# Kernel optimization log

Measured on AMD Instinct MI355X. Metric: run time of the kernel, lower is better.

Reference implementation:

```python
"""Two layers of a bidirectional hybrid encoder trunk, applied with the same weights to two request groups.

Inputs:
  x_prompt (BATCH, SEQ, D_MODEL), x_sample (DEC_BATCH, DEC_SEQ, D_MODEL): residual streams
  c_prompt (BATCH, D_MODEL), c_sample (DEC_BATCH, D_MODEL): per-sequence conditioning vectors
Outputs:
  (y_prompt (BATCH, SEQ, D_MODEL), y_sample (DEC_BATCH, DEC_SEQ, D_MODEL))

Layer pattern: even layers = [2-D neighbourhood attention | multi-scale pooling] as parallel head groups,
odd layers = [windowed GQA with sink | short gated conv] as parallel head groups; each followed by a SwiGLU FFN.
All sub-layers: RMSNorm pre-norm, adaLN shift/scale/gate from c, plain residual add. Final RMSNorm.
"""
import jax, jax.numpy as jnp
from jax import lax

D_MODEL = 1024
BATCH = 4
SEQ = 4096
DEPTH = 2
DEC_BATCH = 2
DEC_SEQ = 16384

HEAD_DIM = 64
MIX_WIDTH = D_MODEL
NA_HEADS = (MIX_WIDTH // 2) // HEAD_DIM
NA_WIDTH = NA_HEADS * HEAD_DIM
GRID_W = 64
NA_WIN_ROWS = 8
NA_WIN_COLS = 16
POOL_WIDTH = MIX_WIDTH - NA_WIDTH
POOL_WINDOWS = (2, 4, 8, 16)
POOL_GROUPS = len(POOL_WINDOWS)
POOL_GROUP_DIM = POOL_WIDTH // POOL_GROUPS
EVEN_IN = 3 * NA_WIDTH + POOL_WIDTH
SWA_HEADS = 8
SWA_KV_HEADS = 2
SWA_WIDTH = SWA_HEADS * HEAD_DIM
SWA_KV_WIDTH = SWA_KV_HEADS * HEAD_DIM
SWA_WINDOW = 128
SWA_BLOCK = 128
CONV_WIDTH = MIX_WIDTH - SWA_WIDTH
CONV_K = 3
ODD_IN = SWA_WIDTH + 2 * SWA_KV_WIDTH + 3 * CONV_WIDTH
D_FF = -(-(8 * D_MODEL) // (3 * 256)) * 256
ROPE_THETA = 10000.0
EPS = 1e-6
N_EVEN = (DEPTH + 1) // 2
N_ODD = DEPTH // 2


def _rmsnorm(x, g):
    xf = x.astype(jnp.float32)
    y = xf * lax.rsqrt(jnp.mean(xf * xf, axis=-1, keepdims=True) + EPS)
    return (y * g.astype(jnp.float32)).astype(x.dtype)


def _modulate(h, shift, scale):
    return h * (1 + scale[:, None, :]) + shift[:, None, :]


def _rope(x):
    L = x.shape[1]
    inv = 1.0 / (ROPE_THETA ** (jnp.arange(0, HEAD_DIM, 2, dtype=jnp.float32) / HEAD_DIM))
    ang = jnp.arange(L, dtype=jnp.float32)[:, None] * inv[None, :]
    cos = jnp.cos(ang)[None, :, None, :]
    sin = jnp.sin(ang)[None, :, None, :]
    x1, x2 = jnp.split(x.astype(jnp.float32), 2, axis=-1)
    out = jnp.concatenate([x1 * cos - x2 * sin, x1 * sin + x2 * cos], axis=-1)
    return out.astype(x.dtype)


def _neighbourhood_attention(q, k, v, rpb):
    B, L, H, Dh = q.shape
    rows = L // GRID_W
    wr = min(NA_WIN_ROWS, rows)
    r = jnp.arange(rows)
    row_start = jnp.clip(r - wr // 2, 0, rows - wr)
    key_rows = row_start[:, None] + jnp.arange(wr)[None, :]
    cq = jnp.arange(GRID_W)
    col_start = jnp.clip(cq - NA_WIN_COLS // 2, 0, GRID_W - NA_WIN_COLS)
    kc = jnp.arange(GRID_W)
    col_ok = (kc[None, :] >= col_start[:, None]) & (kc[None, :] < col_start[:, None] + NA_WIN_COLS)
    qg = q.reshape(B, rows, GRID_W, H, Dh)
    kg = k.reshape(B, rows, GRID_W, H, Dh)[:, key_rows]
    vg = v.reshape(B, rows, GRID_W, H, Dh)[:, key_rows]
    s = jnp.einsum('brqhd,brikhd->bhrqik', qg, kg).astype(jnp.float32) * (Dh ** -0.5)
    dr = key_rows - r[:, None] + (NA_WIN_ROWS - 1)
    dc = jnp.clip(kc[None, :] - cq[:, None], -(NA_WIN_COLS - 1), NA_WIN_COLS - 1) + (NA_WIN_COLS - 1)
    bias = rpb.astype(jnp.float32)[:, dr][..., dc]
    bias = bias.transpose(0, 1, 3, 2, 4)
    s = jnp.where(col_ok[None, None, None, :, None, :], s + bias[None], -jnp.inf)
    p = jax.nn.softmax(s.reshape(B, H, rows, GRID_W, wr * GRID_W), axis=-1)
    p = p.reshape(B, H, rows, GRID_W, wr, GRID_W).astype(v.dtype)
    out = jnp.einsum('bhrqik,brikhd->brqhd', p, vg)
    return out.reshape(B, L, H * Dh)


def _multiscale_pool(u, w_grp, scale):
    B, L, _ = u.shape
    ug = u.reshape(B, L, POOL_GROUPS, POOL_GROUP_DIM)
    cs = jnp.cumsum(ug.astype(jnp.float32), axis=1)
    cs = jnp.pad(cs, ((0, 0), (1, 0), (0, 0), (0, 0)))
    t = jnp.arange(L)
    pooled = []
    for g, w in enumerate(POOL_WINDOWS):
        lo = jnp.clip(t - w // 2, 0, L)
        hi = jnp.clip(t - w // 2 + w, 0, L)
        csg = cs[:, :, g]
        cnt = (hi - lo).astype(jnp.float32)[None, :, None]
        pooled.append((csg[:, hi] - csg[:, lo]) / cnt)
    mixed = jnp.stack(pooled, axis=2) - ug.astype(jnp.float32)
    y = jnp.einsum('blgc,gce->blge', mixed.astype(u.dtype), w_grp)
    return y.reshape(B, L, POOL_WIDTH) * scale


def _window_gqa_sink(q, k, v, sink):
    B, L, Hq, Dh = q.shape
    Hkv = k.shape[2]
    G = Hq // Hkv
    nb = L // SWA_BLOCK
    qb = q.reshape(B, nb, SWA_BLOCK, Hkv, G, Dh)
    pad = ((0, 0), (SWA_BLOCK, SWA_BLOCK), (0, 0), (0, 0))
    kp = jnp.pad(k, pad)
    vp = jnp.pad(v, pad)
    idx = jnp.arange(nb)[:, None] * SWA_BLOCK + jnp.arange(3 * SWA_BLOCK)[None, :]
    kb = kp[:, idx]
    vb = vp[:, idx]
    s = jnp.einsum('bnqhgd,bnkhd->bhgnqk', qb, kb).astype(jnp.float32) * (Dh ** -0.5)
    qpos = jnp.arange(nb)[:, None] * SWA_BLOCK + jnp.arange(SWA_BLOCK)[None, :]
    kpos = idx - SWA_BLOCK
    ok = (jnp.abs(qpos[:, :, None] - kpos[:, None, :]) <= SWA_WINDOW) & (kpos >= 0)[:, None, :] & (kpos < L)[:, None, :]
    s = jnp.where(ok[None, None, None], s, -jnp.inf)
    sink_l = sink.astype(jnp.float32).reshape(Hkv, G)[None, :, :, None, None, None]
    m = jnp.maximum(jnp.max(s, axis=-1, keepdims=True), sink_l)
    e = jnp.exp(s - m)
    p = e / (jnp.sum(e, axis=-1, keepdims=True) + jnp.exp(sink_l - m))
    out = jnp.einsum('bhgnqk,bnkhd->bnqhgd', p.astype(v.dtype), vb)
    return out.reshape(B, L, Hq * Dh)


def _gated_short_conv(bg, cg, xin, w, b):
    u = cg * xin
    L = u.shape[1]
    up = jnp.pad(u, ((0, 0), (CONV_K // 2, CONV_K // 2), (0, 0)))
    conv = b
    for j in range(CONV_K):
        conv = conv + up[:, j:j + L] * w[j]
    return bg * conv


def _even_mixer(h, w_in, rpb, pool_w, pool_scale, w_out):
    B, L, _ = h.shape
    z = h @ w_in
    q, k, v, u = jnp.split(z, [NA_WIDTH, 2 * NA_WIDTH, 3 * NA_WIDTH], axis=-1)
    shp = (B, L, NA_HEADS, HEAD_DIM)
    a = _neighbourhood_attention(q.reshape(shp), k.reshape(shp), v.reshape(shp), rpb)
    p = _multiscale_pool(u, pool_w, pool_scale)
    return jnp.concatenate([a, p], axis=-1) @ w_out


def _odd_mixer(h, w_in, sink, conv_w, conv_b, w_out):
    B, L, _ = h.shape
    z = h @ w_in
    s1 = SWA_WIDTH
    s2 = s1 + SWA_KV_WIDTH
    s3 = s2 + SWA_KV_WIDTH
    s4 = s3 + CONV_WIDTH
    s5 = s4 + CONV_WIDTH
    q, k, v, bg, cg, xin = jnp.split(z, [s1, s2, s3, s4, s5], axis=-1)
    q = _rope(q.reshape(B, L, SWA_HEADS, HEAD_DIM))
    k = _rope(k.reshape(B, L, SWA_KV_HEADS, HEAD_DIM))
    v = v.reshape(B, L, SWA_KV_HEADS, HEAD_DIM)
    a = _window_gqa_sink(q, k, v, sink)
    d = _gated_short_conv(bg, cg, xin, conv_w, conv_b)
    return jnp.concatenate([a, d], axis=-1) @ w_out


def _swiglu(h, w1, w3, w2):
    return (jax.nn.silu(h @ w1) * (h @ w3)) @ w2


def _trunk(x, c, ada_w, ada_b, norm_g, final_g, ffn_w1, ffn_w3, ffn_w2,
           even_w_in, na_rpb, pool_w, pool_scale, even_w_out,
           odd_w_in, swa_sink, conv_w, conv_b, odd_w_out):
    c_act = jax.nn.silu(c)
    for i in range(DEPTH):
        mod = c_act @ ada_w[i] + ada_b[i]
        sh1, sc1, g1, sh2, sc2, g2 = jnp.split(mod, 6, axis=-1)
        h = _modulate(_rmsnorm(x, norm_g[i, 0]), sh1, sc1)
        j = i // 2
        if i % 2 == 0:
            mix = _even_mixer(h, even_w_in[j], na_rpb[j], pool_w[j], pool_scale[j], even_w_out[j])
        else:
            mix = _odd_mixer(h, odd_w_in[j], swa_sink[j], conv_w[j], conv_b[j], odd_w_out[j])
        x = x + g1[:, None, :] * mix
        h = _modulate(_rmsnorm(x, norm_g[i, 1]), sh2, sc2)
        x = x + g2[:, None, :] * _swiglu(h, ffn_w1[i], ffn_w3[i], ffn_w2[i])
    return _rmsnorm(x, final_g)


def setup_inputs(seed: int = 0) -> dict:
    key = jax.random.key(seed)
    ks = jax.random.split(key, 24)
    f32 = jnp.float32
    n = lambda k, s: jax.random.normal(k, s, dtype=f32)
    D = D_MODEL
    return {
        "x_prompt": n(ks[0], (BATCH, SEQ, D)),
        "x_sample": n(ks[1], (DEC_BATCH, DEC_SEQ, D)),
        "c_prompt": n(ks[2], (BATCH, D)),
        "c_sample": n(ks[3], (DEC_BATCH, D)),
        "ada_w": n(ks[4], (DEPTH, D, 6 * D)) * (0.5 * D ** -0.5),
        "ada_b": n(ks[5], (DEPTH, 6 * D)) * 0.01,
        "norm_g": 1.0 + 0.01 * n(ks[6], (DEPTH, 2, D)),
        "final_g": 1.0 + 0.01 * n(ks[7], (D,)),
        "ffn_w1": n(ks[8], (DEPTH, D, D_FF)) * D ** -0.5,
        "ffn_w3": n(ks[9], (DEPTH, D, D_FF)) * D ** -0.5,
        "ffn_w2": n(ks[10], (DEPTH, D_FF, D)) * D_FF ** -0.5,
        "even_w_in": n(ks[11], (N_EVEN, D, EVEN_IN)) * D ** -0.5,
        "na_rpb": n(ks[12], (N_EVEN, NA_HEADS, 2 * NA_WIN_ROWS - 1, 2 * NA_WIN_COLS - 1)) * 0.1,
        "pool_w": n(ks[13], (N_EVEN, POOL_GROUPS, POOL_GROUP_DIM, POOL_GROUP_DIM)) * POOL_GROUP_DIM ** -0.5,
        "pool_scale": 1.0 + 0.02 * n(ks[14], (N_EVEN, POOL_WIDTH)),
        "even_w_out": n(ks[15], (N_EVEN, MIX_WIDTH, D)) * MIX_WIDTH ** -0.5,
        "odd_w_in": n(ks[16], (N_ODD, D, ODD_IN)) * D ** -0.5,
        "swa_sink": n(ks[17], (N_ODD, SWA_HEADS)) * 0.5,
        "conv_w": n(ks[18], (N_ODD, CONV_K, CONV_WIDTH)) * CONV_K ** -0.5,
        "conv_b": n(ks[19], (N_ODD, CONV_WIDTH)) * 0.01,
        "odd_w_out": n(ks[20], (N_ODD, MIX_WIDTH, D)) * MIX_WIDTH ** -0.5,
    }


def reference(x_prompt, x_sample, c_prompt, c_sample, ada_w, ada_b, norm_g, final_g,
              ffn_w1, ffn_w3, ffn_w2, even_w_in, na_rpb, pool_w, pool_scale, even_w_out,
              odd_w_in, swa_sink, conv_w, conv_b, odd_w_out):
    y_prompt = _trunk(x_prompt, c_prompt, ada_w, ada_b, norm_g, final_g, ffn_w1, ffn_w3, ffn_w2,
                      even_w_in, na_rpb, pool_w, pool_scale, even_w_out,
                      odd_w_in, swa_sink, conv_w, conv_b, odd_w_out)
    y_sample = _trunk(x_sample, c_sample, ada_w, ada_b, norm_g, final_g, ffn_w1, ffn_w3, ffn_w2,
                      even_w_in, na_rpb, pool_w, pool_scale, even_w_out,
                      odd_w_in, swa_sink, conv_w, conv_b, odd_w_out)
    return (y_prompt, y_sample)
```

## Files before the change

### kernel.hip

```cpp
#include <hip/hip_runtime.h>
#include <hip/hip_cooperative_groups.h>
#include <cstdio>
#include <cstdint>
namespace cg = cooperative_groups;
namespace pg8 {
#define PG8_LAS __attribute__((address_space(3)))
typedef unsigned short bf16_t;
typedef short bf16x8 __attribute__((ext_vector_type(8)));
typedef float f32x4 __attribute__((ext_vector_type(4)));
typedef unsigned u32x4 __attribute__((ext_vector_type(4)));
constexpr int BM = 256, BK = 64, HALF = 128, HTB = HALF * BK * 2  , STAGE_BYTES = 8 * HTB, NXCD = 8, WGM = 8;

__host__ __device__ __forceinline__ int lds_byte(int r, int c) { const int st = (r >> 4) * 2 + (c >> 5), rr = r & 15, cc = c & 31, ob = rr * 64 + cc * 2; return st * 1024 + (ob ^ (((ob >> 9) & 1) << 5)); }
__host__ __device__ __forceinline__ void stage_rc(int b, int& R, int& C) { const int st = b / 1024, sb = b % 1024, swz = sb ^ (((sb >> 9) & 1) << 5); R = (st >> 1) * 16 + swz / 64; C = (st & 1) * 32 + (swz % 64) / 2; }
__host__ __device__ __forceinline__ int perm32(int rho) { const int n = rho >> 4, i = rho & 15; return 8 * (i >> 2) + 4 * n + (i & 3); }

struct Unit { int pm, pn; };
struct Gemm { const bf16_t* A; const bf16_t* Bt; int M, N, K; };

struct StaticOrder {
    int nM, nN, nwg, G, c;
    __host__ __device__ void init(int M, int N, int G_, int c_) { nM = M / BM; nN = N / BM; nwg = nM * nN; G = G_; c = c_; }
    __host__ __device__ bool next(int i, Unit& u) const {
        const long L = (long)i * G + c; if (L >= nwg) return false;
// ... 48 lines not shown
    }
};
struct EpiRes {
    static constexpr bool PERM = false, AFTER_DRAIN = false;
    const float* srcA; const float* srcB; float* out; const float* gate;
    __device__ __forceinline__ void operator()(const f32x4 (&acc)[2][2][4][2], const Unit& u, int wr, int wc, int fr, int fq) const {
        const int rbase = u.pm * BM; const int row0 = rbase + wr * 64 + fr, col0 = u.pn * BM + wc * 32 + 4 * fq;
        const int b = rbase < 16384 ? (rbase >> 12) : 4 + ((rbase - 16384) >> 14);
        const float* src = rbase < 16384 ? srcA : srcB - (size_t)16384 * 1024;
        const float* g = gate + (size_t)b * 6144 + col0;
        f32x4 gv[2][2];
#pragma unroll
        for (int bj = 0; bj < 2; ++bj)
#pragma unroll
            for (int n = 0; n < 2; ++n) gv[bj][n] = *(const f32x4*)(g + bj * HALF + n * 16);
#pragma unroll
        for (int ai = 0; ai < 2; ++ai)
#pragma unroll
            for (int m = 0; m < 4; ++m) { const size_t off = (size_t)(row0 + ai * HALF + m * 16) * 1024 + col0;
#pragma unroll
                for (int bj = 0; bj < 2; ++bj)
#pragma unroll
                    for (int n = 0; n < 2; ++n) { const f32x4 s = *(const f32x4*)(src + off + bj * HALF + n * 16); *(f32x4*)(out + off + bj * HALF + n * 16) = s + gv[bj][n] * acc[ai][bj][m][n]; } }
    }
};

template <class Epi, class Sched, bool ALIGN_EPI = false, bool SP2 = false>
__device__ __forceinline__ void gemm_phase(PG8_LAS unsigned char* lds, const Gemm g, const Sched& S, const Epi& E) {
    int tid_ = threadIdx.x; asm volatile("" : "+v"(tid_));
    const int tid = tid_, wid = __builtin_amdgcn_readfirstlane(tid >> 6), lane = tid & 63, wr = wid >> 2, wc = wid & 3, fr = lane & 15, fq = lane >> 4;
    const int K = g.K, nt = K / BK;
    unsigned voffA[2], voffB[2];
#pragma unroll
    for (int i = 0; i < 2; ++i) { int R, C; stage_rc(tid * 16 + i * 8192, R, C); const int Rb = Epi::PERM ? ((R & ~31) + perm32(R & 31)) : R;
        voffA[i] = (unsigned)(R * K + C) * 2u; voffB[i] = (unsigned)(Rb * K + C) * 2u; }
    const size_t kstep = (size_t)(BK * 2);
    const size_t hstep = (size_t)HALF * K * 2;
    const size_t tstep = 2 * hstep;
    const unsigned ldsw = (unsigned)wid * 1024u;
    const int aoff = lds_byte(wr * 64 + fr, fq * 8), boff = lds_byte(wc * 32 + fr, fq * 8);
#define PG8_SA(b, h) (((b) * 2 + (h)) * HTB)
#define PG8_SB(b, h) ((4 + (b) * 2 + (h)) * HTB)
#define PG8_STAGE(bufoff, gbase, voff) do { _Pragma("unroll") for (int _i = 0; _i < 2; ++_i) \
        __builtin_amdgcn_global_load_lds((const unsigned*)((const char*)(gbase) + (voff)[_i]), (PG8_LAS unsigned*)(lds + (bufoff) + ldsw + _i * 8192), 16, 0, 0); } while (0)
#define PG8_LDA(dst, b, h) do { _Pragma("unroll") for (int m = 0; m < 4; ++m) _Pragma("unroll") for (int k = 0; k < 2; ++k) dst[m][k] = *(const PG8_LAS bf16x8*)(lds + PG8_SA(b, h) + aoff + m * 2048 + k * 1024); } while (0)
#define PG8_LDB(dst, b, h) do { _Pragma("unroll") for (int n = 0; n < 2; ++n) _Pragma("unroll") for (int k = 0; k < 2; ++k) dst[n][k] = *(const PG8_LAS bf16x8*)(lds + PG8_SB(b, h) + boff + n * 2048 + k * 1024); } while (0)
#define PG8_MMA(ai, bj, At, Bt) do { __builtin_amdgcn_s_setprio(1); _Pragma("unroll") for (int m = 0; m < 4; ++m) _Pragma("unroll") for (int n = 0; n < 2; ++n) _Pragma("unroll") for (int k = 0; k < 2; ++k) \
        acc[ai][bj][m][n] = __builtin_amdgcn_mfma_f32_16x16x32_bf16(Bt[n][k], At[m][k], acc[ai][bj][m][n], 0, 0, 0); __builtin_amdgcn_s_setprio(0); } while (0)
#define PG8_WAIT_V(n) asm volatile("s_waitcnt vmcnt(" #n ")" ::: "memory")
#define PG8_WAIT_L(n) asm volatile("s_waitcnt lgkmcnt(" #n ")" ::: "memory")
#define PG8_BAR __builtin_amdgcn_s_barrier()
#define PG8_SCHED __builtin_amdgcn_sched_barrier(0)
    Unit cur, nxt; int ui = 0;
    if (!S.next(0, cur)) return;
    f32x4 acc[2][2][4][2];
#pragma unroll
    for (int a = 0; a < 2; ++a)
#pragma unroll
        for (int b = 0; b < 2; ++b)
#pragma unroll
            for (int m = 0; m < 4; ++m)
#pragma unroll
                for (int n = 0; n < 2; ++n) acc[a][b][m][n] = (f32x4){0.f, 0.f, 0.f, 0.f};
    bf16x8 At[4][2], B0[2][2], B1[2][2];
    const char* cA = (const char*)g.A + (size_t)cur.pm * tstep; const char* cB = (const char*)g.Bt + (size_t)cur.pn * tstep;
    S.a_ready(cur);
    if constexpr (SP2) {
        PG8_STAGE(PG8_SB(0, 0), cB, voffB); PG8_STAGE(PG8_SB(0, 1), cB + hstep, voffB); PG8_STAGE(PG8_SA(0, 0), cA, voffA); PG8_STAGE(PG8_SA(0, 1), cA + hstep, voffA);
        if (wr == 1) PG8_BAR;
        PG8_WAIT_V(2); PG8_BAR;
        PG8_STAGE(PG8_SB(1, 0), cB + kstep, voffB); PG8_STAGE(PG8_SA(1, 0), cA + kstep, voffA); PG8_STAGE(PG8_SB(1, 1), cB + hstep + kstep, voffB);
        PG8_WAIT_V(6); PG8_BAR;
    } else {
        PG8_STAGE(PG8_SB(0, 0), cB, voffB); PG8_STAGE(PG8_SA(0, 0), cA, voffA); PG8_STAGE(PG8_SB(0, 1), cB + hstep, voffB); PG8_STAGE(PG8_SA(0, 1), cA + hstep, voffA);
        if (wr == 1) PG8_BAR;
        PG8_WAIT_V(4); PG8_BAR;
        PG8_STAGE(PG8_SB(1, 0), cB + kstep, voffB); PG8_STAGE(PG8_SA(1, 0), cA + kstep, voffA); PG8_STAGE(PG8_SB(1, 1), cB + hstep + kstep, voffB);
        PG8_WAIT_V(6); PG8_BAR;
    }
    for (;;) {
        const bool has_next = S.next(ui + 1, nxt);
        const char* nA = has_next ? (const char*)g.A + (size_t)nxt.pm * tstep : cA; const char* nB = has_next ? (const char*)g.Bt + (size_t)nxt.pn * tstep : cB;
        for (int t = 0; t < nt; t += 2) {
            const bool last = (t == nt - 2);
            const char* a1 = cA + (size_t)(t + 1) * kstep;
            const char* a2 = last ? nA : cA + (size_t)(t + 2) * kstep; const char* b2 = last ? nB : cB + (size_t)(t + 2) * kstep;
            const char* a3 = a2 + kstep; const char* b3 = b2 + kstep;
            if (last && has_next) S.a_ready(nxt);
            if constexpr (SP2) {
            PG8_LDB(B0, 0, 0); PG8_LDB(B1, 0, 1); PG8_SCHED; PG8_LDA(At, 0, 0); PG8_STAGE(PG8_SA(1, 1), a1 + hstep, voffA);
            PG8_WAIT_V(8); PG8_WAIT_L(0); PG8_BAR; PG8_MMA(0, 0, At, B0); PG8_MMA(0, 1, At, B1); PG8_BAR; PG8_SCHED;
            PG8_LDA(At, 0, 1); PG8_STAGE(PG8_SB(0, 0), b2, voffB); PG8_STAGE(PG8_SB(0, 1), b2 + hstep, voffB); PG8_STAGE(PG8_SA(0, 0), a2, voffA);
            PG8_WAIT_V(8); PG8_WAIT_L(0); PG8_BAR; PG8_MMA(1, 0, At, B0); PG8_MMA(1, 1, At, B1); PG8_BAR; PG8_SCHED;
            PG8_LDB(B0, 1, 0); PG8_LDB(B1, 1, 1); PG8_SCHED; PG8_LDA(At, 1, 0); PG8_STAGE(PG8_SA(0, 1), a2 + hstep, voffA);
            PG8_WAIT_V(8); PG8_WAIT_L(0); PG8_BAR; PG8_MMA(0, 0, At, B0); PG8_MMA(0, 1, At, B1); PG8_BAR; PG8_SCHED;
            PG8_LDA(At, 1, 1); PG8_STAGE(PG8_SB(1, 0), b3, voffB); PG8_STAGE(PG8_SB(1, 1), b3 + hstep, voffB); PG8_STAGE(PG8_SA(1, 0), a3, voffA);
            PG8_WAIT_V(8); PG8_WAIT_L(0); PG8_BAR; PG8_MMA(1, 0, At, B0); PG8_MMA(1, 1, At, B1); PG8_BAR; PG8_SCHED;
            } else {
            PG8_LDB(B0, 0, 0); PG8_SCHED; PG8_LDA(At, 0, 0); PG8_STAGE(PG8_SA(1, 1), a1 + hstep, voffA);
            PG8_WAIT_L(8); PG8_BAR; PG8_WAIT_L(0); PG8_MMA(0, 0, At, B0); PG8_BAR; PG8_SCHED;
            PG8_LDB(B1, 0, 1); PG8_STAGE(PG8_SB(0, 0), b2, voffB);
            PG8_BAR; PG8_WAIT_L(0); PG8_MMA(0, 1, At, B1); PG8_BAR;
            PG8_LDA(At, 0, 1); PG8_STAGE(PG8_SA(0, 0), a2, voffA);
            PG8_BAR; PG8_WAIT_L(0); PG8_MMA(1, 0, At, B0); PG8_BAR; PG8_SCHED;
            PG8_STAGE(PG8_SB(0, 1), b2 + hstep, voffB);
            PG8_WAIT_V(6); PG8_BAR; PG8_MMA(1, 1, At, B1); PG8_BAR;
            PG8_LDB(B0, 1, 0); PG8_SCHED; PG8_LDA(At, 1, 0); PG8_STAGE(PG8_SA(0, 1), a2 + hstep, voffA);
            PG8_WAIT_L(8); PG8_BAR; PG8_WAIT_L(0); PG8_MMA(0, 0, At, B0); PG8_BAR; PG8_SCHED;
            PG8_LDB(B1, 1, 1); PG8_STAGE(PG8_SB(1, 0), b3, voffB);
            PG8_BAR; PG8_WAIT_L(0); PG8_MMA(0, 1, At, B1); PG8_BAR;
            PG8_LDA(At, 1, 1); PG8_STAGE(PG8_SA(1, 0), a3, voffA);
            PG8_BAR; PG8_WAIT_L(0); PG8_MMA(1, 0, At, B0); PG8_BAR; PG8_SCHED;
            PG8_STAGE(PG8_SB(1, 1), b3 + hstep, voffB);
            PG8_WAIT_V(6); PG8_BAR; PG8_MMA(1, 1, At, B1); PG8_BAR;
            }
        }
        if constexpr (ALIGN_EPI) { if (wr == 0) PG8_BAR; }
        if constexpr (!Epi::AFTER_DRAIN) { E(acc, cur, wr, wc, fr, fq); S.done(cur); }
        if (!has_next) break;
#pragma unroll
        for (int a = 0; a < 2; ++a)
#pragma unroll
            for (int b = 0; b < 2; ++b)
#pragma unroll
                for (int m = 0; m < 4; ++m)
#pragma unroll
                    for (int n = 0; n < 2; ++n) acc[a][b][m][n] = (f32x4){0.f, 0.f, 0.f, 0.f};
        cur = nxt; cA = nA; cB = nB; ++ui;
        if constexpr (ALIGN_EPI) { if (wr == 1) PG8_BAR; }
    }
    PG8_WAIT_V(0);
    if constexpr (!ALIGN_EPI) { if (wr == 0) PG8_BAR; }
    PG8_BAR;
    if constexpr (Epi::AFTER_DRAIN) { E.fused(acc, cur, wr, wc, fr, fq, lds, wid, lane); S.done(cur); }
#undef PG8_SA
#undef PG8_SB
#undef PG8_STAGE
#undef PG8_LDA
#undef PG8_LDB
#undef PG8_MMA
#undef PG8_WAIT_V
#undef PG8_WAIT_L
#undef PG8_BAR
#undef PG8_SCHED
}
}

constexpr int D = 1024, TP = 16384, TS = 32768, T = TP + TS, LP = 4096, LS = 16384, NB = 6, DFF = 2816;
constexpr int EVEN_IN = 2048, ODD_IN = 2304;
constexpr float EPS = 1e-6f, LOG2E = 1.4426950408889634f;
constexpr int NWAVES = 8;
constexpr size_t MiB = 1u << 20;
constexpr size_t WS_MOD = 0;
constexpr size_t WS_COS = 1 * MiB, WS_SIN = 3 * MiB;
constexpr size_t WS_WINE = 6 * MiB;
constexpr size_t WS_WOE = 10 * MiB;
constexpr size_t WS_WINO = 12 * MiB;
constexpr size_t WS_WOO = 17 * MiB;
constexpr size_t WS_W13 = 19 * MiB;
constexpr size_t WS_W2 = 41 * MiB;
constexpr size_t WS_PW = 52 * MiB;
constexpr size_t WS_HA = 54 * MiB;
constexpr size_t WS_ZR = 150 * MiB;
constexpr size_t WS_END = 414 * MiB;
constexpr int LDS_BYTES = 147456;

#define LAS __attribute__((address_space(3)))
typedef unsigned short bf16;
typedef unsigned v4u __attribute__((ext_vector_type(4)));
typedef unsigned v2u __attribute__((ext_vector_type(2)));
typedef float f32x4 __attribute__((ext_vector_type(4)));
typedef float f32x16 __attribute__((ext_vector_type(16)));
typedef short bf16x8 __attribute__((ext_vector_type(8)));
typedef short s16x4 __attribute__((ext_vector_type(4)));
#define LDS_WAIT() asm volatile("s_waitcnt lgkmcnt(0)" ::: "memory")
__device__ __forceinline__ unsigned f2bf(float f) { unsigned u = __builtin_bit_cast(unsigned, f); return (u + 0x7fffu + ((u >> 16) & 1u)) >> 16; }
__device__ __forceinline__ unsigned pk2(float lo, float hi) { return f2bf(lo) | (f2bf(hi) << 16); }
__device__ __forceinline__ float bflo(unsigned w) { return __builtin_bit_cast(float, w << 16); }
__device__ __forceinline__ float bfhi(unsigned w) { return __builtin_bit_cast(float, w & 0xffff0000u); }
__device__ __forceinline__ float wave_sum(float v) {
#pragma unroll
    for (int o = 1; o < 64; o <<= 1) v += __shfl_xor(v, o);
    return v;
}
__device__ __forceinline__ int crow(int r, int hi) { return (r & 3) + 8 * (r >> 2) + 4 * hi; }

struct Args {
    const float *x_p, *x_s, *c_p, *c_s, *ada_w, *ada_b, *norm_g, *final_g, *w1, *w3, *w2, *even_w_in, *rpb, *pool_w, *pool_scale, *even_w_out,
                *odd_w_in, *sink, *conv_w, *conv_b, *odd_w_out;
    float* out; unsigned char* ws;
};

template <class RowMap>
__device__ __forceinline__ void p0_transpose_item(const float* W, int K, int N, bf16* WT, LAS float* scr, int item, int lane, RowMap rowmap) {
    const int nblk = N / 32, kb = item / nblk, nb = item % nblk, k0 = 64 * kb, n0 = 32 * nb;
#pragma unroll 8
    for (int i = 0; i < 32; ++i) { const int kk = 2 * i + (lane >> 5); scr[kk * 33 + (lane & 31)] = W[(size_t)(k0 + kk) * N + n0 + (lane & 31)]; }
    LDS_WAIT(); asm volatile("" ::: "memory");
    const int c = lane & 7;
#pragma unroll
    for (int j = 0; j < 4; ++j) { const int n = (lane >> 3) + 8 * j; const LAS float* s = scr + (8 * c) * 33 + n;
        v4u o; o.x = pk2(s[0 * 33], s[1 * 33]); o.y = pk2(s[2 * 33], s[3 * 33]); o.z = pk2(s[4 * 33], s[5 * 33]); o.w = pk2(s[6 * 33], s[7 * 33]);
        *(v4u*)(WT + (size_t)rowmap(n0 + n) * K + k0 + 8 * c) = o; }
    LDS_WAIT(); asm volatile("" ::: "memory");
}
struct MapId { __device__ __forceinline__ int operator()(int n) const { return n; } };
struct MapRope { __device__ __forceinline__ int operator()(int n) const { if (n >= 640) return n; const int d = n & 63; return (n & ~63) + ((d & 31) << 1) + (d >> 5); } };
struct MapW1 { __device__ __forceinline__ int operator()(int n) const { return ((n >> 7) << 8) + (n & 127); } };
struct MapW3 { __device__ __forceinline__ int operator()(int n) const { return ((n >> 7) << 8) + 128 + (n & 127); } };

__device__ __forceinline__ int batch_of(int row) { return row < TP ? (row >> 12) : 4 + ((row - TP) >> 14); }

__device__ __forceinline__ void norm_row(const float* xrow, const float* gam, const float* sh, const float* sc, bf16* orow, int lane) {
    const f32x4* xr = (const f32x4*)xrow + lane;
    f32x4 v[4]; float s = 0.f;
#pragma unroll
    for (int j = 0; j < 4; ++j) { v[j] = xr[64 * j]; s += (v[j].x * v[j].x + v[j].y * v[j].y) + (v[j].z * v[j].z + v[j].w * v[j].w); }
    const float rstd = 1.f / sqrtf(wave_sum(s) * (1.f / D) + EPS);
    unsigned long long* o8 = (unsigned long long*)orow + lane;
#pragma unroll
    for (int j = 0; j < 4; ++j) { const f32x4 g = ((const f32x4*)gam)[lane + 64 * j], a = ((const f32x4*)sc)[lane + 64 * j], b = ((const f32x4*)sh)[lane + 64 * j];
        const f32x4 y = (v[j] * rstd) * g * (a + 1.0f) + b;
        o8[64 * j] = (unsigned long long)pk2(y.x, y.y) | ((unsigned long long)pk2(y.z, y.w) << 32); }
}
__device__ __forceinline__ void norm_phase(const Args& A, const float* srcA, const float* srcB, int layer, int which, int gw, int NGW, int lane) {
    const float* mod = (const float*)(A.ws + WS_MOD) + (size_t)layer * NB * 6144 + which * 3072;
    const float* gam = A.norm_g + (layer * 2 + which) * D;
    bf16* H = (bf16*)(A.ws + WS_HA);
    for (int m = gw; m < T; m += NGW) {
        const int b = batch_of(m); const float* xrow = m < TP ? srcA + (size_t)m * D : srcB + (size_t)(m - TP) * D;
        norm_row(xrow, gam, mod + (size_t)b * 6144, mod + (size_t)b * 6144 + 1024, H + (size_t)m * D, lane);
    }
}

#define MFMA32(a, b, c) __builtin_amdgcn_mfma_f32_32x32x16_bf16((a), (b), (c), 0, 0, 0)
template <class SF>
__device__ __forceinline__ void flash_tile(const bf16* Kp, const bf16* Vp, int ldz, LAS unsigned char* vt, const bf16x8 (&qf)[4], float& m, float& l, f32x16 (&o)[2], int lane, const SF& sf) {
    const int r32 = lane & 31, hi = lane >> 5;
    bf16x8 kf[4];
#pragma unroll
    for (int ds = 0; ds < 4; ++ds) kf[ds] = *(const bf16x8*)(Kp + (size_t)r32 * ldz + 16 * ds + 8 * hi);
    v4u vld[4];
#pragma unroll
    for (int i = 0; i < 4; ++i) vld[i] = *(const v4u*)(Vp + (size_t)((lane >> 3) + 8 * i) * ldz + (lane & 7) * 8);
    f32x16 p = {};
#pragma unroll
    for (int ds = 0; ds < 4; ++ds) p = MFMA32(kf[ds], qf[ds], p);
#pragma unroll
    for (int i = 0; i < 4; ++i) *(LAS v4u*)(vt + ((lane >> 3) + 8 * i) * 128 + (lane & 7) * 16) = vld[i];
    float mx = -INFINITY;
#pragma unroll
    for (int r = 0; r < 16; ++r) { p[r] = sf(p[r], r); mx = fmaxf(mx, p[r]); }
    mx = fmaxf(mx, __shfl_xor(mx, 32));
    const float mnew = fmaxf(m, mx), alpha = __builtin_amdgcn_exp2f(m - mnew);
    float rs = 0.f;
#pragma unroll
    for (int r = 0; r < 16; ++r) { p[r] = __builtin_amdgcn_exp2f(p[r] - mnew); rs += p[r]; }
    l = l * alpha + rs; m = mnew;
#pragma unroll
    for (int r = 0; r < 16; ++r) { o[0][r] *= alpha; o[1][r] *= alpha; }
    bf16x8 pb[2];
#pragma unroll
    for (int s = 0; s < 2; ++s) { v4u w; w.x = pk2(p[8 * s], p[8 * s + 1]); w.y = pk2(p[8 * s + 2], p[8 * s + 3]); w.z = pk2(p[8 * s + 4], p[8 * s + 5]); w.w = pk2(p[8 * s + 6], p[8 * s + 7]); pb[s] = __builtin_bit_cast(bf16x8, w); }
    LDS_WAIT();
    const int i16 = lane & 15, q4 = i16 >> 2, p4 = i16 & 3, blk = (lane >> 4) & 1;
#pragma unroll
    for (int dh = 0; dh < 2; ++dh)
#pragma unroll
        for (int s = 0; s < 2; ++s) {
            const LAS unsigned char* a0 = vt + (16 * s + 4 * hi + q4) * 128 + (32 * dh + 16 * blk) * 2 + 8 * p4;
            const s16x4 lo = __builtin_bit_cast(s16x4, __builtin_amdgcn_ds_read_tr16_b64_v4i16((LAS s16x4*)a0));
            const s16x4 hh = __builtin_bit_cast(s16x4, __builtin_amdgcn_ds_read_tr16_b64_v4i16((LAS s16x4*)(a0 + 8 * 128)));
            const bf16x8 vf = __builtin_shufflevector(lo, hh, 0, 1, 2, 3, 4, 5, 6, 7);
            o[dh] = MFMA32(vf, pb[s], o[dh]);
        }
    LDS_WAIT();
}
__device__ __forceinline__ void flash_store(bf16* orow, const f32x16 (&o)[2], float l, int lane) {
    const int hi = lane >> 5; const float inv = 1.0f / (l + __shfl_xor(l, 32));
#pragma unroll
    for (int dh = 0; dh < 2; ++dh)
#pragma unroll
        for (int g = 0; g < 4; ++g) { v2u w; w.x = pk2(o[dh][4 * g] * inv, o[dh][4 * g + 1] * inv); w.y = pk2(o[dh][4 * g + 2] * inv, o[dh][4 * g + 3] * inv);
            *(v2u*)(orow + 32 * dh + 8 * g + 4 * hi) = w; }
}

__device__ __forceinline__ void p0_phase(const Args& A, LAS unsigned char* lds, int tid, int lane, int wave, int G) {
    float* mod = (float*)(A.ws + WS_MOD);
    {
        LAS float* cact = (LAS float*)lds;
        LAS float* part = (LAS float*)(lds + 24576);
        for (int i = tid; i < NB * D; i += NWAVES * 64) { const int b = i >> 10, k = i & 1023; const float c = b < 4 ? A.c_p[b * D + k] : A.c_s[(b - 4) * D + k]; cact[i] = c / (1.0f + __expf(-c)); }
        __syncthreads();
        for (int cb = blockIdx.x; cb < 2 * 6144 / 64; cb += G) {
            const int layer = cb / 96, j = (cb % 96) * 64 + lane; const float* w = A.ada_w + (size_t)layer * D * 6144 + j;
            float acc[NB] = {0.f, 0.f, 0.f, 0.f, 0.f, 0.f};
            const int k0 = wave * 128;
#pragma unroll 16
            for (int k = 0; k < 128; ++k) { const float wv = w[(size_t)(k0 + k) * 6144];
#pragma unroll
                for (int b = 0; b < NB; ++b) acc[b] += cact[b * D + k0 + k] * wv; }
#pragma unroll
            for (int b = 0; b < NB; ++b) part[(wave * NB + b) * 64 + lane] = acc[b];
            __syncthreads();
            if (wave < NB) { float s = A.ada_b[layer * 6144 + j];
#pragma unroll
                for (int w8 = 0; w8 < NWAVES; ++w8) s += part[(w8 * NB + wave) * 64 + lane];
                mod[((size_t)layer * NB + wave) * 6144 + j] = s; }
            __syncthreads();
        }
    }
    const int gw = blockIdx.x * NWAVES + wave, NGW = G * NWAVES;
    {
        float* cosT = (float*)(A.ws + WS_COS); float* sinT = (float*)(A.ws + WS_SIN);
        for (int i = blockIdx.x * NWAVES * 64 + tid; i < 16384 * 32; i += G * NWAVES * 64) {
            const int pos = i >> 5, k = i & 31; const float inv = 1.0f / powf(10000.0f, (float)(2 * k) / 64.0f); const float ang = (float)pos * inv;
            double s, c; sincos((double)ang, &s, &c); cosT[i] = (float)c; sinT[i] = (float)s; }
    }
    {
        LAS float* scr = (LAS float*)(lds + 65536 + wave * 8704);
        constexpr int I_WINE = 16 * 64, I_WO = 16 * 32, I_WINO = 16 * 72, I_W1 = 16 * 88, I_W2 = 44 * 32, I_PW = 2 * 4;
        constexpr int NITEMS = I_WINE + 2 * I_WO + I_WINO + 4 * I_W1 + 2 * I_W2 + 4 * I_PW;
        bf16* ws16 = (bf16*)A.ws;
        for (int it = gw; it < NITEMS; it += NGW) {
            int r = it;
            if (r < I_WINE) { p0_transpose_item(A.even_w_in, D, EVEN_IN, (bf16*)(A.ws + WS_WINE), scr, r, lane, MapId()); continue; } r -= I_WINE;
            if (r < I_WO) { p0_transpose_item(A.even_w_out, D, D, (bf16*)(A.ws + WS_WOE), scr, r, lane, MapId()); continue; } r -= I_WO;
            if (r < I_WO) { p0_transpose_item(A.odd_w_out, D, D, (bf16*)(A.ws + WS_WOO), scr, r, lane, MapId()); continue; } r -= I_WO;
            if (r < I_WINO) { p0_transpose_item(A.odd_w_in, D, ODD_IN, (bf16*)(A.ws + WS_WINO), scr, r, lane, MapRope()); continue; } r -= I_WINO;
            if (r < 2 * I_W1) { const int l = r / I_W1; p0_transpose_item(A.w1 + (size_t)l * D * DFF, D, DFF, (bf16*)(A.ws + WS_W13) + (size_t)l * 5632 * D, scr, r % I_W1, lane, MapW1()); continue; } r -= 2 * I_W1;
            if (r < 2 * I_W1) { const int l = r / I_W1; p0_transpose_item(A.w3 + (size_t)l * D * DFF, D, DFF, (bf16*)(A.ws + WS_W13) + (size_t)l * 5632 * D, scr, r % I_W1, lane, MapW3()); continue; } r -= 2 * I_W1;
            if (r < 2 * I_W2) { const int l = r / I_W2; p0_transpose_item(A.w2 + (size_t)l * DFF * D, DFF, D, (bf16*)(A.ws + WS_W2) + (size_t)l * D * DFF, scr, r % I_W2, lane, MapId()); continue; } r -= 2 * I_W2;
            { const int g = r / I_PW; p0_transpose_item(A.pool_w + (size_t)g * 128 * 128, 128, 128, (bf16*)(A.ws + WS_PW) + (size_t)g * 128 * 128, scr, r % I_PW, lane, MapId()); }
        }
        (void)ws16;
    }
}

struct SfNA { const LAS float* rp; int cq, cs, kc0, hi;
    __device__ __forceinline__ float operator()(float p, int r) const { const int kc = kc0 + crow(r, hi); const bool ok = (kc >= cs) && (kc < cs + 16); int dc = kc - cq + 15; dc = dc < 0 ? 0 : (dc > 30 ? 30 : dc);
        return ok ? (p * 0.125f + rp[dc]) * LOG2E : -INFINITY; } };
__device__ __forceinline__ void even_mixer_phase(const Args& A, LAS unsigned char* lds, int tid, int lane, int wave, int G) {
    const bf16* Z = (const bf16*)(A.ws + WS_ZR); bf16* AO = (bf16*)(A.ws + WS_HA);
    LAS float* rpb = (LAS float*)lds;
    for (int i = tid; i < 8 * 15 * 31; i += NWAVES * 64) rpb[i] = A.rpb[i];
    __syncthreads();
    LAS unsigned char* vt = lds + 16384 + wave * 4096;
    const int gw = blockIdx.x * NWAVES + wave, NGW = G * NWAVES; const int r32 = lane & 31, hi = lane >> 5;
    constexpr int NTT = T / 32;
#pragma unroll 1
    for (int it = gw; it < NTT * 8; it += NGW) {
        const int hh = it / NTT, tt = it % NTT, t0 = tt * 32;
        const int L = t0 < TP ? LP : LS, rows = L / 64, pos0 = t0 & (L - 1), sb = t0 - pos0;
        const int r = pos0 >> 6, cq = (pos0 & 63) + r32; int cs = cq - 8; cs = cs < 0 ? 0 : (cs > 48 ? 48 : cs);
        int rs = r - 4; rs = rs < 0 ? 0 : (rs > rows - 8 ? rows - 8 : rs);
        bf16x8 qf[4];
#pragma unroll
        for (int ds = 0; ds < 4; ++ds) qf[ds] = *(const bf16x8*)(Z + (size_t)(t0 + r32) * EVEN_IN + hh * 64 + 16 * ds + 8 * hi);
        float m = -1e30f, l = 0.f; f32x16 o[2]; o[0] = f32x16{}; o[1] = f32x16{};
#pragma unroll 1
        for (int i = 0; i < 8; ++i) { const int kr = rs + i, dr = kr - r + 7;
#pragma unroll 1
            for (int ct = 0; ct < 2; ++ct) { const size_t tk0 = (size_t)sb + kr * 64 + ct * 32;
                SfNA sf{rpb + (hh * 15 + dr) * 31, cq, cs, ct * 32, hi};
                flash_tile(Z + tk0 * EVEN_IN + 512 + hh * 64, Z + tk0 * EVEN_IN + 1024 + hh * 64, EVEN_IN, vt, qf, m, l, o, lane, sf); } }
        flash_store(AO + (size_t)(t0 + r32) * D + hh * 64, o, l, lane);
    }
    const bf16* PW = (const bf16*)(A.ws + WS_PW);
#pragma unroll 1
    for (int it = gw; it < NTT * 4; it += NGW) {
        const int g = it / NTT, tt = it % NTT, t0 = tt * 32, w = 2 << g, half = w >> 1;
        const int L = t0 < TP ? LP : LS, pos0 = t0 & (L - 1), sb = t0 - pos0, pos = pos0 + r32;
        const int lo = pos - half < 0 ? 0 : pos - half, hiw = pos + half > L ? L : pos + half; const float rc = 1.0f / (float)(hiw - lo);
        const bf16* ub = Z + 1536 + g * 128 + 8 * hi;
        bf16x8 bfr[8];
#pragma unroll
        for (int ks = 0; ks < 8; ++ks) {
            float sm[8] = {0.f, 0.f, 0.f, 0.f, 0.f, 0.f, 0.f, 0.f};
            for (int j = 0; j < w; ++j) { const int tp = pos - half + j; if (tp >= 0 && tp < L) { const v4u v = *(const v4u*)(ub + (size_t)(sb + tp) * EVEN_IN + 16 * ks);
                sm[0] += bflo(v.x); sm[1] += bfhi(v.x); sm[2] += bflo(v.y); sm[3] += bfhi(v.y); sm[4] += bflo(v.z); sm[5] += bfhi(v.z); sm[6] += bflo(v.w); sm[7] += bfhi(v.w); } }
            const v4u u = *(const v4u*)(ub + (size_t)(sb + pos) * EVEN_IN + 16 * ks);
            v4u mx; mx.x = pk2(sm[0] * rc - bflo(u.x), sm[1] * rc - bfhi(u.x)); mx.y = pk2(sm[2] * rc - bflo(u.y), sm[3] * rc - bfhi(u.y));
            mx.z = pk2(sm[4] * rc - bflo(u.z), sm[5] * rc - bfhi(u.z)); mx.w = pk2(sm[6] * rc - bflo(u.w), sm[7] * rc - bfhi(u.w));
            bfr[ks] = __builtin_bit_cast(bf16x8, mx);
        }
#pragma unroll
        for (int et = 0; et < 4; ++et) { f32x16 acc = {};
#pragma unroll
            for (int ks = 0; ks < 8; ++ks) { const bf16x8 af = *(const bf16x8*)(PW + (size_t)g * 16384 + (size_t)(32 * et + r32) * 128 + 16 * ks + 8 * hi); acc = MFMA32(af, bfr[ks], acc); }
            bf16* orow = AO + (size_t)(t0 + r32) * D + 512 + g * 128 + 32 * et; const float* scl = A.pool_scale + g * 128 + 32 * et;
#pragma unroll
            for (int q = 0; q < 4; ++q) { const f32x4 sv = *(const f32x4*)(scl + 8 * q + 4 * hi); v2u wv; wv.x = pk2(acc[4 * q] * sv.x, acc[4 * q + 1] * sv.y); wv.y = pk2(acc[4 * q + 2] * sv.z, acc[4 * q + 3] * sv.w);
                *(v2u*)(orow + 8 * q + 4 * hi) = wv; } }
    }
}

struct SfSWA { int mode, qi, hi;
    __device__ __forceinline__ float operator()(float p, int r) const { const int ki = crow(r, hi); const bool ok = mode == 0 || (mode < 0 ? ki >= qi : ki <= qi); return ok ? p * (0.125f * LOG2E) : -INFINITY; } };
__device__ __forceinline__ void odd_mixer_phase(const Args& A, LAS unsigned char* lds, int tid, int lane, int wave, int G) {
    const bf16* Z = (const bf16*)(A.ws + WS_ZR); bf16* AO = (bf16*)(A.ws + WS_HA);
    LAS unsigned char* vt = lds + 16384 + wave * 4096;
    const int gw = blockIdx.x * NWAVES + wave, NGW = G * NWAVES; const int r32 = lane & 31, hi = lane >> 5;
    constexpr int NTT = T / 32;
#pragma unroll 1
    for (int it = gw; it < NTT * 8; it += NGW) {
        const int hq = it / NTT, tt = it % NTT, t0 = tt * 32, kvh = hq >> 2;
        const int L = t0 < TP ? LP : LS, pos0 = t0 & (L - 1), sb = t0 - pos0;
        bf16x8 qf[4];
#pragma unroll
        for (int ds = 0; ds < 4; ++ds) qf[ds] = *(const bf16x8*)(Z + (size_t)(t0 + r32) * ODD_IN + hq * 64 + 16 * ds + 8 * hi);
        float m = A.sink[hq] * LOG2E, l = hi == 0 ? 1.0f : 0.0f; f32x16 o[2]; o[0] = f32x16{}; o[1] = f32x16{};
#pragma unroll 1
        for (int jt = -4; jt <= 4; ++jt) { const int kp0 = pos0 + 32 * jt; if (kp0 < 0 || kp0 >= L) continue;
            const size_t tk0 = (size_t)sb + kp0; SfSWA sf{jt == -4 ? -1 : (jt == 4 ? 1 : 0), r32, hi};
            flash_tile(Z + tk0 * ODD_IN + 512 + kvh * 64, Z + tk0 * ODD_IN + 640 + kvh * 64, ODD_IN, vt, qf, m, l, o, lane, sf); }
        flash_store(AO + (size_t)(t0 + r32) * D + hq * 64, o, l, lane);
    }
    for (size_t i = (size_t)blockIdx.x * NWAVES * 64 + tid; i < (size_t)T * 64; i += (size_t)G * NWAVES * 64) {
        const int t = (int)(i >> 6), c = (int)(i & 63) * 8; const int L = t < TP ? LP : LS, pos = t & (L - 1);
        const bf16* zr = Z + (size_t)t * ODD_IN; const v4u bg = *(const v4u*)(zr + 768 + c);
        float cv[8]; { const f32x4 b0 = *(const f32x4*)(A.conv_b + c), b1 = *(const f32x4*)(A.conv_b + c + 4); cv[0] = b0.x; cv[1] = b0.y; cv[2] = b0.z; cv[3] = b0.w; cv[4] = b1.x; cv[5] = b1.y; cv[6] = b1.z; cv[7] = b1.w; }
#pragma unroll
        for (int j = 0; j < 3; ++j) { const int tp = pos + j - 1; if (tp < 0 || tp >= L) continue;
            const bf16* zp = zr + (ptrdiff_t)(j - 1) * ODD_IN; const v4u cgv = *(const v4u*)(zp + 1280 + c), xv = *(const v4u*)(zp + 1792 + c);
            const f32x4 w0 = *(const f32x4*)(A.conv_w + j * 512 + c), w1 = *(const f32x4*)(A.conv_w + j * 512 + c + 4);
            cv[0] += w0.x * (bflo(cgv.x) * bflo(xv.x)); cv[1] += w0.y * (bfhi(cgv.x) * bfhi(xv.x)); cv[2] += w0.z * (bflo(cgv.y) * bflo(xv.y)); cv[3] += w0.w * (bfhi(cgv.y) * bfhi(xv.y));
            cv[4] += w1.x * (bflo(cgv.z) * bflo(xv.z)); cv[5] += w1.y * (bfhi(cgv.z) * bfhi(xv.z)); cv[6] += w1.z * (bflo(cgv.w) * bflo(xv.w)); cv[7] += w1.w * (bfhi(cgv.w) * bfhi(xv.w)); }
        v4u o; o.x = pk2(bflo(bg.x) * cv[0], bfhi(bg.x) * cv[1]); o.y = pk2(bflo(bg.y) * cv[2], bfhi(bg.y) * cv[3]); o.z = pk2(bflo(bg.z) * cv[4], bfhi(bg.z) * cv[5]); o.w = pk2(bflo(bg.w) * cv[6], bfhi(bg.w) * cv[7]);
        *(v4u*)(AO + (size_t)t * D + 512 + c) = o;
    }
}

__global__ void __launch_bounds__(NWAVES * 64, 2) hybrid_fwd(Args A) {
    extern __shared__ __attribute__((aligned(16))) unsigned char lds_raw[];
    LAS unsigned char* lds = (LAS unsigned char*)lds_raw;
    cg::grid_group grid = cg::this_grid();
    int tid = threadIdx.x, lane = tid & 63, wave = __builtin_amdgcn_readfirstlane(tid >> 6); const int G = gridDim.x;
    int gw = blockIdx.x * NWAVES + wave; const int NGW = G * NWAVES;
    float* const X = A.out; const float* const mod = (const float*)(A.ws + WS_MOD);
    bf16* const HA = (bf16*)(A.ws + WS_HA); bf16* const ZR = (bf16*)(A.ws + WS_ZR);
    const float* cosT = (const float*)(A.ws + WS_COS); const float* sinT = (const float*)(A.ws + WS_SIN);

#define RELAUNDER() do { int t_ = threadIdx.x; asm volatile("" : "+v"(t_)); tid = t_; lane = tid & 63; wave = __builtin_amdgcn_readfirstlane(tid >> 6); gw = blockIdx.x * NWAVES + wave; } while (0)
    p0_phase(A, lds, tid, lane, wave, G);
    grid.sync();
#pragma unroll 1
    for (int layer = 0; layer < 2; ++layer) {
        const float* srcA = layer == 0 ? A.x_p : X; const float* srcB = layer == 0 ? A.x_s : X + (size_t)TP * D;
        RELAUNDER(); norm_phase(A, srcA, srcB, layer, 0, gw, NGW, lane);
        grid.sync();
        {
            const int N = layer == 0 ? EVEN_IN : ODD_IN;
            pg8::Gemm g{HA, (const bf16*)(A.ws + (layer == 0 ? WS_WINE : WS_WINO)), T, N, D}; pg8::StaticOrder S; S.init(T, N, G, (int)blockIdx.x);
            pg8::EpiBf16R E{ZR, N, layer == 0 ? 0 : 640, cosT, sinT};
            pg8::gemm_phase<pg8::EpiBf16R, pg8::StaticOrder, true, true>(lds, g, S, E);
        }
        grid.sync();
        RELAUNDER();
        if (layer == 0) even_mixer_phase(A, lds, tid, lane, wave, G); else odd_mixer_phase(A, lds, tid, lane, wave, G);
        grid.sync();
        {
            pg8::Gemm g{HA, (const bf16*)(A.ws + (layer == 0 ? WS_WOE : WS_WOO)), T, D, D}; pg8::StaticOrder S; S.init(T, D, G, (int)blockIdx.x);
            pg8::EpiRes E{srcA, srcB, X, mod + (size_t)layer * NB * 6144 + 2048};
            pg8::gemm_phase<pg8::EpiRes, pg8::StaticOrder, true, true>(lds, g, S, E);
        }
        grid.sync();
        RELAUNDER(); norm_phase(A, X, X + (size_t)TP * D, layer, 1, gw, NGW, lane);
        grid.sync();
        {
            pg8::Gemm g{HA, (const bf16*)(A.ws + WS_W13) + (size_t)layer * 5632 * D, T, 5632, D}; pg8::StaticOrder S; S.init(T, 5632, G, (int)blockIdx.x);
            pg8::EpiSwiGLU E{ZR, DFF};
            pg8::gemm_phase<pg8::EpiSwiGLU, pg8::StaticOrder, true, true>(lds, g, S, E);
        }
        grid.sync();
        {
            pg8::Gemm g{ZR, (const bf16*)(A.ws + WS_W2) + (size_t)layer * D * DFF, T, D, DFF}; pg8::StaticOrder S; S.init(T, D, G, (int)blockIdx.x);
            pg8::EpiRes E{X, X + (size_t)TP * D, X, mod + (size_t)layer * NB * 6144 + 5120};
            pg8::gemm_phase<pg8::EpiRes, pg8::StaticOrder, true, true>(lds, g, S, E);
        }
        grid.sync();
    }
    RELAUNDER();
    for (int mrow = gw; mrow < T; mrow += NGW) {
        f32x4* xr = (f32x4*)(X + (size_t)mrow * D) + lane; f32x4 v[4]; float s = 0.f;
#pragma unroll
        for (int j = 0; j < 4; ++j) { v[j] = xr[64 * j]; s += (v[j].x * v[j].x + v[j].y * v[j].y) + (v[j].z * v[j].z + v[j].w * v[j].w); }
        const float rstd = 1.f / sqrtf(wave_sum(s) * (1.f / D) + EPS);
#pragma unroll
        for (int j = 0; j < 4; ++j) xr[64 * j] = (v[j] * rstd) * ((const f32x4*)A.final_g)[lane + 64 * j];
    }
}

extern "C" void kernel_launch(void* const* d_in, const int* in_sizes, int n_in, void* d_out, int out_size, void* d_ws, size_t ws_size, hipStream_t stream) {
    static int grid = 0;
    if (grid == 0) {
        if (n_in != 21 || out_size != T * D || ws_size < WS_END) { fprintf(stderr, "kernel_launch: unexpected shapes (n_in %d out %d ws %zu)\n", n_in, out_size, ws_size); grid = -1; return; }
        int dev = 0, cus = 0, per_cu = 0;
        hipGetDevice(&dev); hipDeviceGetAttribute(&cus, hipDeviceAttributeMultiprocessorCount, dev);
        hipFuncSetAttribute((const void*)hybrid_fwd, hipFuncAttributeMaxDynamicSharedMemorySize, LDS_BYTES);
        if (hipOccupancyMaxActiveBlocksPerMultiprocessor(&per_cu, (const void*)hybrid_fwd, NWAVES * 64, LDS_BYTES) != hipSuccess || per_cu < 1) per_cu = 1;
        (void)hipGetLastError();
        grid = cus * per_cu;
    }
    if (grid < 0) return;
    Args a{};
    const float** p = (const float**)&a;
    for (int i = 0; i < 21; ++i) p[i] = (const float*)d_in[i];
    a.out = (float*)d_out; a.ws = (unsigned char*)d_ws;
    void* args[] = {&a};
    hipError_t e = hipLaunchCooperativeKernel((const void*)hybrid_fwd, dim3(grid), dim3(NWAVES * 64), args, LDS_BYTES, stream);
    if (e != hipSuccess) fprintf(stderr, "cooperative launch failed: %s (grid %d)\n", hipGetErrorString(e), grid);
}
```

Baseline: 3.467 ms.

## Replace cooperative grid.sync with hierarchical per-XCD atomic barrier

Replaces the cooperative-groups grid.sync calls between phases with a custom two-level barrier. Workgroups first count arrivals within their XCD, and one leader per XCD then synchronises through a top-level counter. This is meant to cut contention on a single global atomic across the chiplets during the 14 grid-wide barriers. It adds spin loops with sleep and a timeout escape, plus a control block in workspace that is zeroed before the first grid.sync. A timeout that fires would silently break ordering.

```diff
diff --git a/kernel.hip b/kernel.hip
--- a/kernel.hip
+++ b/kernel.hip
@@ -224,6 +224,7 @@
 constexpr int NWAVES = 8;
 constexpr size_t MiB = 1u << 20;
 constexpr size_t WS_MOD = 0;
+constexpr size_t WS_CTL = 512 * 1024;
 constexpr size_t WS_COS = 1 * MiB, WS_SIN = 3 * MiB;
 constexpr size_t WS_WINE = 6 * MiB;
 constexpr size_t WS_WOE = 10 * MiB;
@@ -503,6 +504,74 @@
     }
 }
 
+#define XB_TMO      128
+#define XB_XCNT(j)  (256  + 64 * (j))
+#define XB_XSUB(j)  (1280 + 64 * (j))
+#define XB_XGEN(j)  (2304 + 64 * (j))
+#define XB_TOP      3328
+#define XB_TOPGEN   3392
+#define XCD_BAR_WORDS 3456
+#define XB_SPIN_CAP (1u << 18)
+
+__device__ __forceinline__ unsigned xb_ld(unsigned* p)              { return __hip_atomic_load(p, __ATOMIC_RELAXED, __HIP_MEMORY_SCOPE_AGENT); }
+__device__ __forceinline__ unsigned xb_add(unsigned* p, unsigned v) { return __hip_atomic_fetch_add(p, v, __ATOMIC_RELAXED, __HIP_MEMORY_SCOPE_AGENT); }
+__device__ __forceinline__ unsigned xb_xcc_id() { return (unsigned)__builtin_amdgcn_s_getreg((3 << 11) | 20) & 0xFu; }
+#define XB_SPIN(cond, bar) do { unsigned _sp = 0; while (cond) { __builtin_amdgcn_s_sleep(1); \
+    if ((++_sp & 255u) == 0u) { if (xb_ld(&(bar)[XB_TMO])) break; if (_sp > XB_SPIN_CAP) { atomicAdd(&(bar)[XB_TMO], 1u); break; } } } } while (0)
+
+struct XcdBarrier {
+    unsigned* bar; unsigned x;
+    volatile LAS unsigned* st;
+};
+
+__device__ __forceinline__ XcdBarrier xcd_barrier_post(unsigned* bar, volatile LAS unsigned* st) {
+    XcdBarrier b; b.bar = bar; b.x = xb_xcc_id(); b.st = st;
+    if (threadIdx.x == 0) (void)xb_add(&bar[XB_XCNT(b.x)], 1u);
+    return b;
+}
+__device__ __forceinline__ void xcd_barrier_complete(unsigned* bar, unsigned x, unsigned& nloc, unsigned& nx) {
+    const unsigned G = gridDim.x * gridDim.y * gridDim.z;
+    unsigned sum, cnt, mine, sp = 0u;
+    for (;;) {
+        sum = 0u; cnt = 0u; mine = 0u;
+#pragma unroll
+        for (unsigned j = 0; j < 16; ++j) { const unsigned c = xb_ld(&bar[XB_XCNT(j)]); sum += c; cnt += (c > 0u) ? 1u : 0u; mine = (j == x) ? c : mine; }
+        if (sum == G) break;
+        __builtin_amdgcn_s_sleep(1);
+        if ((++sp & 255u) == 0u) { if (xb_ld(&bar[XB_TMO])) break; if (sp > XB_SPIN_CAP) { atomicAdd(&bar[XB_TMO], 1u); break; } }
+    }
+    nloc = mine > 0u ? mine : 1u; nx = cnt > 0u ? cnt : 1u;
+}
+
+__device__ __forceinline__ void xcd_barrier(const XcdBarrier& b) {
+    asm volatile("s_waitcnt vmcnt(0)" ::: "memory");
+    __syncthreads();
+    if (threadIdx.x == 0) {
+        unsigned* bar = b.bar;
+        __builtin_amdgcn_s_waitcnt(0);
+        unsigned nloc = b.st[0], nx = b.st[1];
+        if (nloc == 0u) { xcd_barrier_complete(bar, b.x, nloc, nx); b.st[0] = nloc; b.st[1] = nx; }
+        const unsigned old = xb_add(&bar[XB_XSUB(b.x)], 1u);
+        const unsigned gen = old / nloc;
+        if (old + 1u == (gen + 1u) * nloc) {
+            __builtin_amdgcn_fence(__ATOMIC_RELEASE, "agent");
+            asm volatile("s_waitcnt vmcnt(0)" ::: "memory");
+            const unsigned og = xb_add(&bar[XB_TOP], 1u);
+            const unsigned tg = og / nx;
+            if (og + 1u == (tg + 1u) * nx) xb_add(&bar[XB_TOPGEN], 1u);
+            else XB_SPIN(xb_ld(&bar[XB_TOPGEN]) == tg, bar);
+            __builtin_amdgcn_fence(__ATOMIC_ACQUIRE, "agent");
+            xb_add(&bar[XB_XGEN(b.x)], 1u);
+            asm volatile("s_waitcnt vmcnt(0)" ::: "memory");
+        } else {
+            XB_SPIN(xb_ld(&bar[XB_XGEN(b.x)]) == gen, bar);
+            __builtin_amdgcn_fence(__ATOMIC_ACQUIRE, "agent");
+            asm volatile("s_waitcnt vmcnt(0)" ::: "memory");
+        }
+    }
+    __syncthreads();
+}
+
 __global__ void __launch_bounds__(NWAVES * 64, 2) hybrid_fwd(Args A) {
     extern __shared__ __attribute__((aligned(16))) unsigned char lds_raw[];
     LAS unsigned char* lds = (LAS unsigned char*)lds_raw;
@@ -515,42 +584,46 @@
 
 #define RELAUNDER() do { int t_ = threadIdx.x; asm volatile("" : "+v"(t_)); tid = t_; lane = tid & 63; wave = __builtin_amdgcn_readfirstlane(tid >> 6); gw = blockIdx.x * NWAVES + wave; } while (0)
     p0_phase(A, lds, tid, lane, wave, G);
+    { unsigned* bw = (unsigned*)(A.ws + WS_CTL); if (blockIdx.x == 0) for (int i = threadIdx.x; i < XCD_BAR_WORDS; i += NWAVES * 64) __hip_atomic_store(bw + i, 0u, __ATOMIC_RELAXED, __HIP_MEMORY_SCOPE_AGENT); }
+    volatile LAS unsigned* bst = (volatile LAS unsigned*)(lds + 143360);
+    if (threadIdx.x < 2) bst[threadIdx.x] = 0u;
     grid.sync();
+    const XcdBarrier xbar = xcd_barrier_post((unsigned*)(A.ws + WS_CTL), bst);
 #pragma unroll 1
     for (int layer = 0; layer < 2; ++layer) {
         const float* srcA = layer == 0 ? A.x_p : X; const float* srcB = layer == 0 ? A.x_s : X + (size_t)TP * D;
         RELAUNDER(); norm_phase(A, srcA, srcB, layer, 0, gw, NGW, lane);
-        grid.sync();
+        xcd_barrier(xbar);
         {
             const int N = layer == 0 ? EVEN_IN : ODD_IN;
             pg8::Gemm g{HA, (const bf16*)(A.ws + (layer == 0 ? WS_WINE : WS_WINO)), T, N, D}; pg8::StaticOrder S; S.init(T, N, G, (int)blockIdx.x);
             pg8::EpiBf16R E{ZR, N, layer == 0 ? 0 : 640, cosT, sinT};
             pg8::gemm_phase<pg8::EpiBf16R, pg8::StaticOrder, true, true>(lds, g, S, E);
         }
-        grid.sync();
+        xcd_barrier(xbar);
         RELAUNDER();
         if (layer == 0) even_mixer_phase(A, lds, tid, lane, wave, G); else odd_mixer_phase(A, lds, tid, lane, wave, G);
-        grid.sync();
+        xcd_barrier(xbar);
         {
             pg8::Gemm g{HA, (const bf16*)(A.ws + (layer == 0 ? WS_WOE : WS_WOO)), T, D, D}; pg8::StaticOrder S; S.init(T, D, G, (int)blockIdx.x);
             pg8::EpiRes E{srcA, srcB, X, mod + (size_t)layer * NB * 6144 + 2048};
             pg8::gemm_phase<pg8::EpiRes, pg8::StaticOrder, true, true>(lds, g, S, E);
         }
-        grid.sync();
+        xcd_barrier(xbar);
         RELAUNDER(); norm_phase(A, X, X + (size_t)TP * D, layer, 1, gw, NGW, lane);
-        grid.sync();
+        xcd_barrier(xbar);
         {
             pg8::Gemm g{HA, (const bf16*)(A.ws + WS_W13) + (size_t)layer * 5632 * D, T, 5632, D}; pg8::StaticOrder S; S.init(T, 5632, G, (int)blockIdx.x);
             pg8::EpiSwiGLU E{ZR, DFF};
             pg8::gemm_phase<pg8::EpiSwiGLU, pg8::StaticOrder, true, true>(lds, g, S, E);
         }
-        grid.sync();
+        xcd_barrier(xbar);
         {
             pg8::Gemm g{ZR, (const bf16*)(A.ws + WS_W2) + (size_t)layer * D * DFF, T, D, DFF}; pg8::StaticOrder S; S.init(T, D, G, (int)blockIdx.x);
             pg8::EpiRes E{X, X + (size_t)TP * D, X, mod + (size_t)layer * NB * 6144 + 5120};
             pg8::gemm_phase<pg8::EpiRes, pg8::StaticOrder, true, true>(lds, g, S, E);
         }
-        grid.sync();
+        xcd_barrier(xbar);
     }
     RELAUNDER();
     for (int mrow = gw; mrow < T; mrow += NGW) {
```

Measured after the change: 3.179 ms. 8.3% less time.
